# Optimization experiments

Measured on AMD Instinct MI355X. Metric: run time of the kernel, lower is better.

The kernel has to match this reference:

```python
import jax, jax.numpy as jnp
from jax import lax
import numpy as np

D_MODEL = 1024
BATCH = 8
SEQ = 2048
DEPTH = 1

MEM_LEN = 256
HEAD_DIM = 64
NSA_HEADS = 16
NSA_KV_GROUPS = 4
NSA_HPG = NSA_HEADS // NSA_KV_GROUPS
CMP_LEN = 32
CMP_STRIDE = 16
CMP_HIDDEN = 256
SEL_BLOCK = 64
SEL_TOPK = 8
WINDOW = 512
Q_BLOCK = 128
ROPE_THETA = 500000.0
ROPE_DIM = HEAD_DIM // 4
RNN_WIDTH = D_MODEL
RNN_BLOCKS = 16
RNN_BLOCK_DIM = RNN_WIDTH // RNN_BLOCKS
CONV_WIDTH = 4
RGLRU_C = 8.0
XATTN_HEADS = 4
XATTN_WIDTH = XATTN_HEADS * HEAD_DIM
D_FF = 4 * D_MODEL
N_BRANCHES = 3
RMS_EPS = 1e-6

NSA_Q = NSA_HEADS * HEAD_DIM
NSA_KV = NSA_KV_GROUPS * HEAD_DIM
NSA_GATES = NSA_HEADS * 3
IN_WIDTHS = (NSA_Q, NSA_KV, NSA_KV, NSA_KV, NSA_KV, NSA_KV, NSA_KV, NSA_GATES,
             RNN_WIDTH, RNN_WIDTH, XATTN_WIDTH, N_BRANCHES * D_MODEL)
D_IN = sum(IN_WIDTHS)


def rms_norm(x, g):
    xf = x.astype(jnp.float32)
    y = xf * lax.rsqrt(jnp.mean(xf * xf, axis=-1, keepdims=True) + RMS_EPS)
    return (y * g.astype(jnp.float32)).astype(x.dtype)


def masked_softmax(s, mask):
    s = jnp.where(mask, s.astype(jnp.float32), -jnp.inf)
    m = jnp.max(s, axis=-1, keepdims=True)
    m = jnp.where(jnp.isfinite(m), m, 0.0)
    e = jnp.exp(s - m)
    return e / jnp.maximum(jnp.sum(e, axis=-1, keepdims=True), 1e-30)


def rope_tables(pos):
    inv = 1.0 / (ROPE_THETA ** (jnp.arange(0, ROPE_DIM, 2, dtype=jnp.float32) / ROPE_DIM))
    ang = pos.astype(jnp.float32)[:, None] * inv[None, :]
    return jnp.cos(ang), jnp.sin(ang)


def apply_partial_rope(x, cos, sin):
    half = ROPE_DIM // 2
    xf = x.astype(jnp.float32)
    x1 = xf[..., :half]
    x2 = xf[..., half:ROPE_DIM]
    out = jnp.concatenate([x1 * cos - x2 * sin, x2 * cos + x1 * sin, xf[..., ROPE_DIM:]], axis=-1)
    return out.astype(x.dtype)


def cmp_to_sel_weights(n_cmp, n_sel):
    c0 = np.arange(n_cmp)[:, None] * CMP_STRIDE
    s0 = np.arange(n_sel)[None, :] * SEL_BLOCK
    ov = np.clip(np.minimum(c0 + CMP_LEN, s0 + SEL_BLOCK) - np.maximum(c0, s0), 0, None)
    return (ov / CMP_LEN).astype(np.float32)


def compress_blocks(kv, pos_emb, w1, w2):
    B, G, S, hd = kv.shape
    n_cmp = (S - CMP_LEN) // CMP_STRIDE + 1
    idx = jnp.arange(n_cmp)[:, None] * CMP_STRIDE + jnp.arange(CMP_LEN)[None, :]
    blocks = kv[:, :, idx, :] + pos_emb
    flat = blocks.reshape(B, G, n_cmp, CMP_LEN * hd)
    return jax.nn.gelu(flat @ w1) @ w2


def nsa_mixer(q, k_c, v_c, k_s, v_s, k_w, v_w, gates):
    B, G, Hg, S, hd = q.shape
    n_cmp = k_c.shape[2]
    n_sel = S // SEL_BLOCK
    n_top = min(SEL_TOPK, n_sel)
    nq = S // Q_BLOCK
    scale = HEAD_DIM ** -0.5
    c2s = jnp.asarray(cmp_to_sel_weights(n_cmp, n_sel))
    cmp_end = jnp.arange(n_cmp) * CMP_STRIDE + (CMP_LEN - 1)
    ks_blocks = k_s.reshape(B, G, n_sel, SEL_BLOCK, hd)
    vs_blocks = v_s.reshape(B, G, n_sel, SEL_BLOCK, hd)
    kw_pad = jnp.pad(k_w, ((0, 0), (0, 0), (WINDOW, 0), (0, 0)))
    vw_pad = jnp.pad(v_w, ((0, 0), (0, 0), (WINDOW, 0), (0, 0)))
    bi = jnp.arange(B)[:, None, None, None]
    gi = jnp.arange(G)[None, :, None, None]
    blk_ids = jnp.arange(n_sel)

    def block(args):
        i, q_b, g_b = args
        t = i * Q_BLOCK + jnp.arange(Q_BLOCK)
        s_c = jnp.einsum('bghqd,bgnd->bghqn', q_b, k_c) * scale
        p_c = masked_softmax(s_c, cmp_end[None, :] <= t[:, None])
        o_c = jnp.einsum('bghqn,bgnd->bghqd', p_c.astype(q_b.dtype), v_c)
        imp = jnp.einsum('bghqn,ns->bgqs', p_c, c2s)
        cur = (t // SEL_BLOCK)[:, None]
        forced = (blk_ids == 0) | (blk_ids == cur) | (blk_ids == cur - 1)
        future = blk_ids * SEL_BLOCK > t[:, None]
        imp = jnp.where(forced, jnp.inf, jnp.where(future, -jnp.inf, imp))
        _, idx = lax.top_k(imp, n_top)
        k_g = ks_blocks[bi, gi, idx]
        v_g = vs_blocks[bi, gi, idx]
        key_pos = (idx[..., None] * SEL_BLOCK + jnp.arange(SEL_BLOCK)).reshape(B, G, 1, Q_BLOCK, n_top * SEL_BLOCK)
        s_s = jnp.einsum('bghqd,bgqkld->bghqkl', q_b, k_g).reshape(B, G, Hg, Q_BLOCK, n_top * SEL_BLOCK) * scale
        p_s = masked_softmax(s_s, key_pos <= t[:, None])
        o_s = jnp.einsum('bghqkl,bgqkld->bghqd',
                         p_s.astype(q_b.dtype).reshape(B, G, Hg, Q_BLOCK, n_top, SEL_BLOCK), v_g)
        start = i * Q_BLOCK
        k_b = lax.dynamic_slice_in_dim(kw_pad, start, Q_BLOCK + WINDOW, axis=2)
        v_b = lax.dynamic_slice_in_dim(vw_pad, start, Q_BLOCK + WINDOW, axis=2)
        w_pos = start - WINDOW + jnp.arange(Q_BLOCK + WINDOW)
        mask_w = (w_pos[None, :] <= t[:, None]) & (w_pos[None, :] > t[:, None] - WINDOW)
        s_w = jnp.einsum('bghqd,bgkd->bghqk', q_b, k_b) * scale
        p_w = masked_softmax(s_w, mask_w)
        o_w = jnp.einsum('bghqk,bgkd->bghqd', p_w.astype(q_b.dtype), v_b)
        return g_b[..., 0:1] * o_c + g_b[..., 1:2] * o_s + g_b[..., 2:3] * o_w

    q_blocks = jnp.moveaxis(q.reshape(B, G, Hg, nq, Q_BLOCK, hd), 3, 0)
    g_blocks = jnp.moveaxis(gates.reshape(B, G, Hg, nq, Q_BLOCK, 3), 3, 0)
    out = lax.map(block, (jnp.arange(nq), q_blocks, g_blocks))
    out = jnp.moveaxis(out, 0, 3).reshape(B, G, Hg, S, hd)
    return out.transpose(0, 3, 1, 2, 4).reshape(B, S, G * Hg * hd)


def causal_depthwise_conv(x, w, b):
    S = x.shape[1]
    xp = jnp.pad(x, ((0, 0), (CONV_WIDTH - 1, 0), (0, 0)))
    y = b
    for k in range(CONV_WIDTH):
        y = y + xp[:, k:k + S, :] * w[k]
    return y


def rg_lru(xr, w_a, b_a, w_i, b_i, lam):
    B, S, C = xr.shape
    xb = xr.reshape(B, S, RNN_BLOCKS, RNN_BLOCK_DIM)
    r = jax.nn.sigmoid(jnp.einsum('bsnk,nkj->bsnj', xb, w_a).reshape(B, S, C) + b_a)
    gi = jax.nn.sigmoid(jnp.einsum('bsnk,nkj->bsnj', xb, w_i).reshape(B, S, C) + b_i)
    log_a = -RGLRU_C * r.astype(jnp.float32) * jax.nn.softplus(-lam.astype(jnp.float32))
    a = jnp.exp(log_a)
    mult = jnp.sqrt(-jnp.expm1(2.0 * log_a))
    u = mult * (gi * xr).astype(jnp.float32)

    def combine(c1, c2):
        a1, b1 = c1
        a2, b2 = c2
        return a1 * a2, a2 * b1 + b2

    _, h = lax.associative_scan(combine, (a, u), axis=1)
    return h.astype(xr.dtype)


def cross_attention(q_x, mem, g_mem, w_mem_kv, w_xo):
    B, S, _ = q_x.shape
    M = mem.shape[1]
    q = q_x.reshape(B, S, XATTN_HEADS, HEAD_DIM)
    kv = (rms_norm(mem, g_mem) @ w_mem_kv).reshape(B, M, 2, XATTN_HEADS, HEAD_DIM)
    s = jnp.einsum('bshd,bmhd->bhsm', q, kv[:, :, 0]) * (HEAD_DIM ** -0.5)
    p = jax.nn.softmax(s.astype(jnp.float32), axis=-1).astype(q.dtype)
    o = jnp.einsum('bhsm,bmhd->bshd', p, kv[:, :, 1]).reshape(B, S, XATTN_WIDTH)
    return o @ w_xo


def setup_inputs(seed: int = 0) -> dict:
    key = jax.random.key(seed)
    ks = jax.random.split(key, 32)
    L = DEPTH

    def nrm(k, shape, fan_in):
        return jax.random.normal(k, shape, jnp.float32) * (fan_in ** -0.5)

    def gain(k, shape):
        return 1.0 + 0.02 * jax.random.normal(k, shape, jnp.float32)

    def small(k, shape):
        return 0.02 * jax.random.normal(k, shape, jnp.float32)

    u = jax.random.uniform(ks[20], (L, RNN_WIDTH), jnp.float32, 0.9, 0.999) ** (1.0 / RGLRU_C)
    rg_lambda = jnp.log(u) - jnp.log1p(-u)
    return {
        "x": jax.random.normal(ks[0], (BATCH, SEQ, D_MODEL), jnp.float32),
        "mem": jax.random.normal(ks[1], (BATCH, MEM_LEN, D_MODEL), jnp.float32),
        "g_mix": gain(ks[2], (L, D_MODEL)),
        "w_in": nrm(ks[3], (L, D_MODEL, D_IN), D_MODEL),
        "cmp_pos_k": small(ks[4], (L, CMP_LEN, HEAD_DIM)),
        "cmp_pos_v": small(ks[5], (L, CMP_LEN, HEAD_DIM)),
        "w_cmp_k1": nrm(ks[6], (L, CMP_LEN * HEAD_DIM, CMP_HIDDEN), CMP_LEN * HEAD_DIM),
        "w_cmp_k2": nrm(ks[7], (L, CMP_HIDDEN, HEAD_DIM), CMP_HIDDEN),
        "w_cmp_v1": nrm(ks[8], (L, CMP_LEN * HEAD_DIM, CMP_HIDDEN), CMP_LEN * HEAD_DIM),
        "w_cmp_v2": nrm(ks[9], (L, CMP_HIDDEN, HEAD_DIM), CMP_HIDDEN),
        "conv_w": nrm(ks[10], (L, CONV_WIDTH, RNN_WIDTH), CONV_WIDTH),
        "conv_b": small(ks[11], (L, RNN_WIDTH)),
        "w_rg_a": nrm(ks[12], (L, RNN_BLOCKS, RNN_BLOCK_DIM, RNN_BLOCK_DIM), RNN_BLOCK_DIM),
        "b_rg_a": small(ks[13], (L, RNN_WIDTH)),
        "w_rg_i": nrm(ks[14], (L, RNN_BLOCKS, RNN_BLOCK_DIM, RNN_BLOCK_DIM), RNN_BLOCK_DIM),
        "b_rg_i": small(ks[15], (L, RNN_WIDTH)),
        "rg_lambda": rg_lambda,
        "g_mem": gain(ks[16], (L, D_MODEL)),
        "w_mem_kv": nrm(ks[17], (L, D_MODEL, 2 * XATTN_WIDTH), D_MODEL),
        "w_xo": nrm(ks[18], (L, XATTN_WIDTH, D_MODEL), XATTN_WIDTH),
        "w_o": nrm(ks[19], (L, D_MODEL, D_MODEL), D_MODEL),
        "g_mlp": gain(ks[21], (L, D_MODEL)),
        "w_up": nrm(ks[22], (L, D_MODEL, D_FF), D_MODEL),
        "w_down": nrm(ks[23], (L, D_FF, D_MODEL), D_FF),
        "g_final": gain(ks[24], (D_MODEL,)),
    }


def reference(x, mem, g_mix, w_in, cmp_pos_k, cmp_pos_v, w_cmp_k1, w_cmp_k2, w_cmp_v1, w_cmp_v2,
              conv_w, conv_b, w_rg_a, b_rg_a, w_rg_i, b_rg_i, rg_lambda, g_mem, w_mem_kv, w_xo,
              w_o, g_mlp, w_up, w_down, g_final):
    B, S, D = x.shape
    G, Hg, hd = NSA_KV_GROUPS, NSA_HPG, HEAD_DIM
    offsets = np.cumsum(IN_WIDTHS)[:-1].tolist()
    cos, sin = rope_tables(jnp.arange(S))
    n_cmp = (S - CMP_LEN) // CMP_STRIDE + 1
    cos_c, sin_c = rope_tables(jnp.arange(n_cmp) * CMP_STRIDE + (CMP_LEN - 1))

    def to_groups(t):
        return t.reshape(B, S, G, hd).transpose(0, 2, 1, 3)

    h = x
    for l in range(DEPTH):
        u = rms_norm(h, g_mix[l])
        z = u @ w_in[l]
        (q_n, kc_raw, vc_raw, k_s, v_s, k_w, v_w, nsa_g,
         x_rnn, g_rnn, q_x, merge_g) = jnp.split(z, offsets, axis=-1)

        q = q_n.reshape(B, S, G, Hg, hd).transpose(0, 2, 3, 1, 4)
        q = apply_partial_rope(q, cos, sin)
        k_s = apply_partial_rope(to_groups(k_s), cos, sin)
        k_w = apply_partial_rope(to_groups(k_w), cos, sin)
        k_c = compress_blocks(to_groups(kc_raw), cmp_pos_k[l], w_cmp_k1[l], w_cmp_k2[l])
        k_c = apply_partial_rope(k_c, cos_c, sin_c)
        v_c = compress_blocks(to_groups(vc_raw), cmp_pos_v[l], w_cmp_v1[l], w_cmp_v2[l])
# ... rest of the reference not shown
```

## Files before the change

kernel.hip:

```cpp
#include <hip/hip_runtime.h>
#include <hip/hip_cooperative_groups.h>
#include <cstdint>
#include <cstdio>
namespace cg = cooperative_groups;

#ifndef MULTI
#define MULTI 0
#endif

typedef unsigned short bf16_t;
typedef short bf16x8 __attribute__((ext_vector_type(8)));
typedef float f32x4 __attribute__((ext_vector_type(4)));
typedef __bf16 bfv2 __attribute__((ext_vector_type(2)));
typedef float f32x2 __attribute__((ext_vector_type(2)));
typedef unsigned u32x4 __attribute__((ext_vector_type(4)));
typedef unsigned u32x2 __attribute__((ext_vector_type(2)));
#define DEV __device__ __forceinline__
DEV int opaque_tid() { int t = threadIdx.x & 255; asm volatile("" : "+v"(t)); return t; }
DEV int opaque_tid512() { int t = threadIdx.x; asm volatile("" : "+v"(t)); return t; }
#define MFMA16(a, b, c) __builtin_amdgcn_mfma_f32_16x16x32_bf16((a), (b), (c), 0, 0, 0)

constexpr int T = 16384, S = 2048;
constexpr int ZW = 4480;
constexpr int C_Q = 0, C_KC = 1024, C_VC = 1280, C_KS = 1536, C_KW = 1792, C_XR = 2048, C_GR = 3072, C_QX = 4096, C_G = 4352;
// ... 428 lines not shown
                bf16_t* dst = (u.pn == 17) ? VST : VWT;
                const int c = (col0 & 255) + 4 * fq, b = row >> 11, t = row & 2047;
#pragma unroll
                for (int j = 0; j < 4; ++j) { const int cc = c + j; dst[((size_t)((b * 4 + (cc >> 6)) * 64 + (cc & 63))) * S + t] = f2bf(a[j]); }
            } else {
                const bool rope = (col0 < 1024 || (col0 >= 1536 && col0 < 2048)) && ((col0 & 63) == 0);
                if (rope) {
                    const int t = row & 2047, i0 = 4 * (fq & 1);
                    const float4 cs = *(const float4*)(ropec + t * 8 + i0), sn = *(const float4*)(ropes + t * 8 + i0);
                    const float c4[4] = {cs.x, cs.y, cs.z, cs.w}, s4[4] = {sn.x, sn.y, sn.z, sn.w};
#pragma unroll
                    for (int j = 0; j < 4; ++j) {
                        const float pr = __shfl_xor(a[j], 32);
                        a[j] = (fq & 2) ? (a[j] * c4[j] + pr * s4[j]) : (a[j] * c4[j] - pr * s4[j]);
                    }
                }
                int zc0 = col0;
                if (col0 >= 4864) {
                    zc0 = col0 - 512;
#pragma unroll
                    for (int j = 0; j < 4; ++j) a[j] = sigm(a[j]);
                }
                if (zc0 < ZW) *(uint2*)(ZA + (size_t)row * ZW + zc0 + 4 * fq) = pk4(a);
            }
        }
    }
};
struct PEpiHid {
    PG8_EPI_HEAD
    bf16_t *HK, *HV; const float* pb;
    DEV void operator()(const f32x4 (&acc)[2][2][4][2], const pg8::Unit& u, int wr, int wc, int fr, int fq) const {
        asm volatile("" : "+v"(fr), "+v"(fq));
        bf16_t* H = u.pn ? HV : HK;
        PG8_FOR_TILES {
            const int r = u.pm * 256 + ai * 128 + wr * 64 + m * 16 + fr, c = bj * 128 + wc * 32 + n * 16 + 4 * fq;
            float4 bb = *(const float4*)(pb + (u.pn * 8) * 256 + c);
#pragma unroll
            for (int kc = 1; kc < 8; ++kc) { const float4 t4 = *(const float4*)(pb + (u.pn * 8 + kc) * 256 + c); bb.x += t4.x; bb.y += t4.y; bb.z += t4.z; bb.w += t4.w; }
            f32x4 a = acc[ai][bj][m][n];
            a[0] = gelu_t(a[0] + bb.x); a[1] = gelu_t(a[1] + bb.y); a[2] = gelu_t(a[2] + bb.z); a[3] = gelu_t(a[3] + bb.w);
            if (r < NCROWS) *(uint2*)(H + (size_t)r * 256 + c) = pk4(a);
        }
    }
};
struct PEpiMemKV {
    PG8_EPI_HEAD
    bf16_t *MK, *MVT;
    DEV void operator()(const f32x4 (&acc)[2][2][4][2], const pg8::Unit& u, int wr, int wc, int fr, int fq) const {
        asm volatile("" : "+v"(fr), "+v"(fq));
        PG8_FOR_TILES {
            const int r = u.pm * 256 + ai * 128 + wr * 64 + m * 16 + fr, c = u.pn * 256 + bj * 128 + wc * 32 + n * 16 + 4 * fq;
            const int b = r >> 8, mm = r & 255;
            const f32x4 a = acc[ai][bj][m][n];
            if (u.pn == 0) { const int h = (c >> 6) & 3, d = c & 63; *(uint2*)(MK + ((size_t)(b * 4 + h) * 256 + mm) * 64 + d) = pk4(a); }
            else {
#pragma unroll
                for (int j = 0; j < 4; ++j) { const int cc = c + j, h = (cc >> 6) & 3, d = cc & 63; MVT[((size_t)(b * 4 + h) * 64 + d) * 256 + mm] = f2bf(a[j]); }
            }
        }
    }
};
template <int ACT>
struct PEpiBf {
    PG8_EPI_HEAD
    bf16_t* O; int ldo;
    DEV void operator()(const f32x4 (&acc)[2][2][4][2], const pg8::Unit& u, int wr, int wc, int fr, int fq) const {
        asm volatile("" : "+v"(fr), "+v"(fq));
        PG8_FOR_TILES {
            const int r = u.pm * 256 + ai * 128 + wr * 64 + m * 16 + fr, c = u.pn * 256 + bj * 128 + wc * 32 + n * 16 + 4 * fq;
            f32x4 a = acc[ai][bj][m][n];
            if (ACT == 1) {
#pragma unroll
                for (int j = 0; j < 4; ++j) { const float v = fmaxf(a[j], 0.f); a[j] = v * v; }
            }
            *(uint2*)(O + (size_t)r * ldo + c) = pk4(a);
        }
    }
};
struct PEpiRes {
    PG8_EPI_HEAD
    const float* R; float* O;
    DEV void operator()(const f32x4 (&acc)[2][2][4][2], const pg8::Unit& u, int wr, int wc, int fr, int fq) const {
        asm volatile("" : "+v"(fr), "+v"(fq));
        PG8_FOR_TILES {
            const size_t o = (size_t)(u.pm * 256 + ai * 128 + wr * 64 + m * 16 + fr) * 1024 + u.pn * 256 + bj * 128 + wc * 32 + n * 16 + 4 * fq;
            const f32x4 r = *(const f32x4*)(R + o);
            *(f32x4*)(O + o) = r + acc[ai][bj][m][n];
        }
    }
};
struct PEpiMerge {
    PG8_EPI_HEAD
    const bf16_t *ZA, *YX; bf16_t* Y;
    DEV void operator()(const f32x4 (&acc)[2][2][4][2], const pg8::Unit& u, int wr, int wc, int fr, int fq) const {
        asm volatile("" : "+v"(fr), "+v"(fq));
        const int ch = u.pn * 64 + wc * 16 + 4 * fq;
#pragma unroll
        for (int ai = 0; ai < 2; ++ai)
#pragma unroll
            for (int m = 0; m < 4; ++m) {
                const size_t row = (size_t)(u.pm * 256 + ai * 128 + wr * 64 + m * 16 + fr);
                const uint2 a = *(const uint2*)(ZA + row * ZW + C_Q + ch), b = *(const uint2*)(ZA + row * ZW + C_GR + ch), c = *(const uint2*)(YX + row * 1024 + ch);
                const f32x4 g0 = acc[ai][0][m][0], g1 = acc[ai][0][m][1], g2 = acc[ai][1][m][0];
                f32x4 y;
                y[0] = sigm(g0[0]) * lo_f(a.x) + sigm(g1[0]) * lo_f(b.x) + sigm(g2[0]) * lo_f(c.x);
                y[1] = sigm(g0[1]) * hi_f(a.x) + sigm(g1[1]) * hi_f(b.x) + sigm(g2[1]) * hi_f(c.x);
                y[2] = sigm(g0[2]) * lo_f(a.y) + sigm(g1[2]) * lo_f(b.y) + sigm(g2[2]) * lo_f(c.y);
                y[3] = sigm(g0[3]) * hi_f(a.y) + sigm(g1[3]) * hi_f(b.y) + sigm(g2[3]) * hi_f(c.y);
                *(uint2*)(Y + row * 1024 + ch) = pk4(y);
            }
    }
};

DEV bool tile_map(int idx, int NT, int& pm, int& pn) {
    const int x = idx & 7, pl = (idx >> 3) & 3, pmid = (idx >> 5) & 7, st = idx >> 8;
    pm = pmid * 8 + x;
    pn = st * 4 + pl;
    return pn < NT;
}
DEV int tile_count(int NT) { return ((NT + 3) / 4) * 256; }

DEV void cmp2_job(const Params& P, int job) {
    char* aux = (char*)P.out;
    const int lane = threadIdx.x & 63, w = (threadIdx.x & 255) >> 6;
    const int wj = job * 4 + w;
    const int which = wj >= NCROWS ? 1 : 0;
    const int r = wj - which * NCROWS;
    const int bg = r / NCMP, n = r - bg * NCMP;
    const bf16_t* hid = (const bf16_t*)(aux + (which ? O_HIDV : O_HIDK)) + (size_t)r * 256;
    const float* w2 = which ? P.wv2 : P.wk2;
    float acc = 0.f;
#pragma unroll 8
    for (int k = 0; k < 256; ++k) acc += bf2f(hid[k]) * w2[k * 64 + lane];
    if (!which) {
        const int pos = 16 * n + 31, i = lane & 7;
        const float cs = ((const float*)(aux + O_ROPEC))[pos * 8 + i], sn = ((const float*)(aux + O_ROPES))[pos * 8 + i];
        const float pr = __shfl_xor(acc, 8);
        float o = acc;
        if (lane < 16) o = (lane & 8) ? (acc * cs + pr * sn) : (acc * cs - pr * sn);
        bf16_t* KC = (bf16_t*)(aux + O_KC);
        KC[((size_t)bg * 128 + n) * 64 + lane] = f2bf(o);
        if (n == NCMP - 1) KC[((size_t)bg * 128 + 127) * 64 + lane] = 0;
    } else {
        bf16_t* VCT = (bf16_t*)(aux + O_VCT);
        VCT[((size_t)bg * 64 + lane) * 128 + n] = f2bf(acc);
        if (n == NCMP - 1) VCT[((size_t)bg * 64 + lane) * 128 + 127] = 0;
    }
}

DEV void rnn_job(const Params& P, int job, char* smem, bool dry) {
    char* aux = (char*)P.out;
    bf16_t* ZA = (bf16_t*)(P.ws + W_ZA);
    const int b = job >> 6, n = (job >> 2) & 15, ct = job & 3;
    bf16_t* sX = (bf16_t*)smem;
    float* sXf = (float*)(smem + 9216);
    float* sCw = (float*)(smem + 9216 + 16640);
    float* sSum = (float*)(smem + 9216 + 16640 + 1280);
    bf16_t* sRaw = (bf16_t*)(smem + 9216 + 16640 + 1280 + 2048);
    const int tid = opaque_tid(), w = tid >> 6, lane = tid & 63, fr = lane & 15, fq = lane >> 4;
    const bf16_t* WAT = (const bf16_t*)(aux + O_WAT) + n * 4096;
    const bf16_t* WIT = (const bf16_t*)(aux + O_WIT) + n * 4096;
    bf16x8 wa[2], wi[2];
#pragma unroll
    for (int ks = 0; ks < 2; ++ks) {
        wa[ks] = *(const bf16x8*)(WAT + (16 * ct + fr) * 64 + 32 * ks + 8 * fq);
        wi[ks] = *(const bf16x8*)(WIT + (16 * ct + fr) * 64 + 32 * ks + 8 * fq);
    }
    const int c = n * 64 + 16 * ct + fr;
    const float ba = P.b_a[c], bi = P.b_i[c], cl = -8.0f * log1pf(__expf(-P.lam[c]));
    float carry = 0.f;
    __syncthreads();
    for (int i = tid; i < 320; i += 256) sCw[i] = (i < 256) ? P.conv_w[(i >> 6) * 1024 + n * 64 + (i & 63)] : P.conv_b[n * 64 + (i & 63)];
    const int lt = tid >> 2, cg = (tid & 3) * 16;
    const bf16_t* xbase = ZA + (size_t)(b * S) * ZW + C_XR + n * 64 + cg;
    bf16_t* sRaw2 = sRaw + 67 * 72;
    u32x4 xm0, xm1, xh0 = {0u, 0u, 0u, 0u}, xh1 = {0u, 0u, 0u, 0u};
    { const u32x4* xp = (const u32x4*)(xbase + (size_t)lt * ZW); xm0 = xp[0]; xm1 = xp[1]; }
    *(u32x4*)(sRaw + (lt + 3) * 72 + cg) = xm0; *(u32x4*)(sRaw + (lt + 3) * 72 + cg + 8) = xm1;
    if (tid < 12) { *(u32x4*)(sRaw + lt * 72 + cg) = xh0; *(u32x4*)(sRaw + lt * 72 + cg + 8) = xh1; }
    { const u32x4* xp = (const u32x4*)(xbase + (size_t)(64 + lt) * ZW); xm0 = xp[0]; xm1 = xp[1];
      if (tid < 12) { const u32x4* hp = (const u32x4*)(xbase + (size_t)(61 + lt) * ZW); xh0 = hp[0]; xh1 = hp[1]; } }
    __syncthreads();
#pragma unroll 1
    for (int chunk = 0; chunk < 32; ++chunk) {
        const int tc = chunk * 64;
        const bf16_t* rawc = (chunk & 1) ? sRaw2 : sRaw;
        bf16_t* rawn = (chunk & 1) ? sRaw : sRaw2;
        bf16_t gv[4];
#pragma unroll
        for (int j = 0; j < 4; ++j) gv[j] = ZA[(size_t)(b * S + tc + 16 * w + 4 * fq + j) * ZW + C_GR + n * 64 + 16 * ct + fr];
        {
            float xv[16];
#pragma unroll
            for (int e4 = 0; e4 < 4; ++e4) { const float4 bb = *(const float4*)(sCw + 256 + cg + 4 * e4); xv[4 * e4] = bb.x; xv[4 * e4 + 1] = bb.y; xv[4 * e4 + 2] = bb.z; xv[4 * e4 + 3] = bb.w; }
#pragma unroll
            for (int k = 0; k < 4; ++k) {
                const u32x4 v0 = *(const u32x4*)(rawc + (lt + k) * 72 + cg), v1 = *(const u32x4*)(rawc + (lt + k) * 72 + cg + 8);
                const unsigned u[8] = {v0.x, v0.y, v0.z, v0.w, v1.x, v1.y, v1.z, v1.w};
#pragma unroll
                for (int e4 = 0; e4 < 4; ++e4) {
                    const float4 wv = *(const float4*)(sCw + k * 64 + cg + 4 * e4);
                    xv[4 * e4] += wv.x * lo_f(u[2 * e4]);
                    xv[4 * e4 + 1] += wv.y * hi_f(u[2 * e4]);
                    xv[4 * e4 + 2] += wv.z * lo_f(u[2 * e4 + 1]);
                    xv[4 * e4 + 3] += wv.w * hi_f(u[2 * e4 + 1]);
                }
            }
            if ((tid & 3) == ct) {
#pragma unroll
                for (int e = 0; e < 16; ++e) sXf[lt * 17 + e] = xv[e];
            }
            u32x4 o0 = {pk2(xv[0], xv[1]), pk2(xv[2], xv[3]), pk2(xv[4], xv[5]), pk2(xv[6], xv[7])};
            u32x4 o1 = {pk2(xv[8], xv[9]), pk2(xv[10], xv[11]), pk2(xv[12], xv[13]), pk2(xv[14], xv[15])};
            *(u32x4*)(sX + lt * 72 + cg) = o0;
            *(u32x4*)(sX + lt * 72 + cg + 8) = o1;
        }
        __syncthreads();
        f32x4 R = (f32x4){0.f, 0.f, 0.f, 0.f}, I = (f32x4){0.f, 0.f, 0.f, 0.f};
#pragma unroll
        for (int ks = 0; ks < 2; ++ks) {
            const bf16x8 af = *(const bf16x8*)(sX + (16 * w + fr) * 72 + 32 * ks + 8 * fq);
            R = MFMA16(af, wa[ks], R); I = MFMA16(af, wi[ks], I);
        }
        if (chunk + 1 < 32) {
            *(u32x4*)(rawn + (lt + 3) * 72 + cg) = xm0; *(u32x4*)(rawn + (lt + 3) * 72 + cg + 8) = xm1;
            if (tid < 12) { *(u32x4*)(rawn + lt * 72 + cg) = xh0; *(u32x4*)(rawn + lt * 72 + cg + 8) = xh1; }
        }
        float hl[4], pc[4];
        float h = 0.f, pcum = 1.f;
#pragma unroll
        for (int j = 0; j < 4; ++j) {
            const float xcv = sXf[(16 * w + 4 * fq + j) * 17 + fr];
            const float rg = sigm(R[j] + ba), gi = sigm(I[j] + bi);
            const float la = rg * cl;
            const float a_ = __expf(la);
            const float mult = sqrtf(fmaxf(1.f - a_ * a_, 0.f));
            const float u = mult * gi * xcv;
            h = a_ * h + u; pcum *= a_;
            hl[j] = h; pc[j] = pcum;
        }
        float A = pcum, H = h;
        float A1 = __shfl_up(A, 16), H1 = __shfl_up(H, 16);
        if (fq >= 1) { H = A * H1 + H; A = A * A1; }
        float A2 = __shfl_up(A, 32), H2 = __shfl_up(H, 32);
        if (fq >= 2) { H = A * H2 + H; A = A * A2; }
        float Ax = __shfl_up(A, 16), Hx = __shfl_up(H, 16);
        const float Ae = fq == 0 ? 1.f : Ax, He = fq == 0 ? 0.f : Hx;
        if (fq == 3) { sSum[w * 16 + fr] = A; sSum[64 + w * 16 + fr] = H; }
        __syncthreads();
        if (chunk + 2 < 32) {
            const u32x4* xp = (const u32x4*)(xbase + (size_t)(tc + 128 + lt) * ZW); xm0 = xp[0]; xm1 = xp[1];
            if (tid < 12) { const u32x4* hp = (const u32x4*)(xbase + (size_t)(tc + 125 + lt) * ZW); xh0 = hp[0]; xh1 = hp[1]; }
        }
        float cin = carry, mycin = 0.f;
#pragma unroll
        for (int ww = 0; ww < 4; ++ww) {
            if (ww == w) mycin = cin;
            cin = sSum[ww * 16 + fr] * cin + sSum[64 + ww * 16 + fr];
        }
        carry = cin;
        const float sq = Ae * mycin + He;
#pragma unroll
        for (int j = 0; j < 4; ++j) {
            const float hfin = hl[j] + pc[j] * sq;
            const size_t grow = (size_t)(b * S + tc + 16 * w + 4 * fq + j);
            bf16_t* op = dry ? ((bf16_t*)(P.ws + W_YX) + grow * 1024 + n * 64 + 16 * ct + fr) : (ZA + grow * ZW + C_GR + n * 64 + 16 * ct + fr);
            *op = f2bf(gelu_t(bf2f(gv[j])) * hfin);
        }
    }
}

constexpr float EXPC = 0.125f * 1.4426950408889634f;
struct AttnAcc { f32x4 o[4][2]; float m[2], l[2]; };
DEV void attn_init(AttnAcc& a) {
#pragma unroll
    for (int d = 0; d < 4; ++d)
#pragma unroll
        for (int q = 0; q < 2; ++q) a.o[d][q] = (f32x4){0.f, 0.f, 0.f, 0.f};
    a.m[0] = a.m[1] = -INFINITY; a.l[0] = a.l[1] = 0.f;
}
DEV bf16x8 mk8(unsigned a, unsigned b, unsigned c, unsigned d) { u32x4 u = {a, b, c, d}; return __builtin_bit_cast(bf16x8, u); }

template <class MF>
DEV void attn_step(const bf16_t* sK, const bf16_t* sVt, int vstride, const bf16x8 (&qf)[2][2], AttnAcc& st, const MF& mf, int fr, int fq) {
    f32x4 s[4][2];
#pragma unroll
    for (int kt = 0; kt < 4; ++kt) {
        s[kt][0] = (f32x4){0.f, 0.f, 0.f, 0.f}; s[kt][1] = (f32x4){0.f, 0.f, 0.f, 0.f};
#pragma unroll
        for (int ks = 0; ks < 2; ++ks) {
            const bf16x8 kf = *(const bf16x8*)(sK + (16 * kt + fr) * 80 + 32 * ks + 8 * fq);
            s[kt][0] = MFMA16(kf, qf[0][ks], s[kt][0]);
            s[kt][1] = MFMA16(kf, qf[1][ks], s[kt][1]);
        }
    }
#pragma unroll
    for (int qt = 0; qt < 2; ++qt) {
        float ps = 0.f;
#pragma unroll
        for (int kt = 0; kt < 4; ++kt)
#pragma unroll
            for (int j = 0; j < 4; ++j) {
                const float p = mf(qt, 16 * kt + 4 * fq + j) ? __builtin_amdgcn_exp2f(s[kt][qt][j] * EXPC) : 0.f;
                s[kt][qt][j] = p; ps += p;
            }
        st.l[qt] += ps;
    }
#pragma unroll
    for (int ks = 0; ks < 2; ++ks) {
        bf16x8 pf[2];
#pragma unroll
        for (int qt = 0; qt < 2; ++qt)
            pf[qt] = mk8(pk2(s[2 * ks][qt][0], s[2 * ks][qt][1]), pk2(s[2 * ks][qt][2], s[2 * ks][qt][3]),
                         pk2(s[2 * ks + 1][qt][0], s[2 * ks + 1][qt][1]), pk2(s[2 * ks + 1][qt][2], s[2 * ks + 1][qt][3]));
#pragma unroll
        for (int dt = 0; dt < 4; ++dt) {
            const u32x2 v0 = *(const u32x2*)(sVt + (16 * dt + fr) * vstride + 32 * ks + 4 * fq);
            const u32x2 v1 = *(const u32x2*)(sVt + (16 * dt + fr) * vstride + 32 * ks + 16 + 4 * fq);
            const bf16x8 vf = mk8(v0.x, v0.y, v1.x, v1.y);
            st.o[dt][0] = MFMA16(vf, pf[0], st.o[dt][0]);
            st.o[dt][1] = MFMA16(vf, pf[1], st.o[dt][1]);
        }
    }
}
DEV void attn_step_fast(const bf16_t* sK, const bf16_t* sVt, const bf16x8 (&qf)[2][2], AttnAcc& st, const float (&bitoff)[2], int fr, int fq) {
    f32x4 s[4][2];
#pragma unroll
    for (int kt = 0; kt < 4; ++kt) {
        s[kt][0] = (f32x4){0.f, 0.f, 0.f, 0.f}; s[kt][1] = (f32x4){0.f, 0.f, 0.f, 0.f};
#pragma unroll
        for (int ks = 0; ks < 2; ++ks) {
            const bf16x8 kf = *(const bf16x8*)(sK + (16 * kt + fr) * 80 + 32 * ks + 8 * fq);
            s[kt][0] = MFMA16(kf, qf[0][ks], s[kt][0]);
            s[kt][1] = MFMA16(kf, qf[1][ks], s[kt][1]);
        }
    }
#pragma unroll
    for (int qt = 0; qt < 2; ++qt) {
        const float off = bitoff[qt];
        float ps = 0.f;
#pragma unroll
        for (int kt = 0; kt < 4; ++kt)
#pragma unroll
            for (int j = 0; j < 4; ++j) { const float p = __builtin_amdgcn_exp2f(fmaf(s[kt][qt][j], EXPC, off)); s[kt][qt][j] = p; ps += p; }
        st.l[qt] += ps;
    }
#pragma unroll
    for (int ks = 0; ks < 2; ++ks) {
        bf16x8 pf[2];
#pragma unroll
        for (int qt = 0; qt < 2; ++qt)
            pf[qt] = mk8(pk2(s[2 * ks][qt][0], s[2 * ks][qt][1]), pk2(s[2 * ks][qt][2], s[2 * ks][qt][3]),
                         pk2(s[2 * ks + 1][qt][0], s[2 * ks + 1][qt][1]), pk2(s[2 * ks + 1][qt][2], s[2 * ks + 1][qt][3]));
#pragma unroll
        for (int dt = 0; dt < 4; ++dt) {
            const u32x2 v0 = *(const u32x2*)(sVt + (16 * dt + fr) * 72 + 32 * ks + 4 * fq);
            const u32x2 v1 = *(const u32x2*)(sVt + (16 * dt + fr) * 72 + 32 * ks + 16 + 4 * fq);
            const bf16x8 vf = mk8(v0.x, v0.y, v1.x, v1.y);
            st.o[dt][0] = MFMA16(vf, pf[0], st.o[dt][0]);
            st.o[dt][1] = MFMA16(vf, pf[1], st.o[dt][1]);
        }
    }
}
template <int QT>
DEV void attn_half_fast(const bf16_t* sK, const bf16_t* sVt, const bf16x8 (&qf)[2][2], AttnAcc& st, float bitoff, int fr, int fq) {
    f32x4 s[4];
#pragma unroll
    for (int kt = 0; kt < 4; ++kt) {
        s[kt] = (f32x4){0.f, 0.f, 0.f, 0.f};
#pragma unroll
        for (int ks = 0; ks < 2; ++ks) {
            const bf16x8 kf = *(const bf16x8*)(sK + (16 * kt + fr) * 80 + 32 * ks + 8 * fq);
            s[kt] = MFMA16(kf, qf[QT][ks], s[kt]);
        }
    }
    const float off = bitoff;
    float ps = 0.f;
#pragma unroll
    for (int kt = 0; kt < 4; ++kt)
#pragma unroll
        for (int j = 0; j < 4; ++j) { const float p = __builtin_amdgcn_exp2f(fmaf(s[kt][j], EXPC, off)); s[kt][j] = p; ps += p; }
    st.l[QT] += ps;
#pragma unroll
    for (int ks = 0; ks < 2; ++ks) {
        const bf16x8 pf = mk8(pk2(s[2 * ks][0], s[2 * ks][1]), pk2(s[2 * ks][2], s[2 * ks][3]), pk2(s[2 * ks + 1][0], s[2 * ks + 1][1]), pk2(s[2 * ks + 1][2], s[2 * ks + 1][3]));
#pragma unroll
        for (int dt = 0; dt < 4; ++dt) {
            const u32x2 v0 = *(const u32x2*)(sVt + (16 * dt + fr) * 72 + 32 * ks + 4 * fq);
            const u32x2 v1 = *(const u32x2*)(sVt + (16 * dt + fr) * 72 + 32 * ks + 16 + 4 * fq);
            st.o[dt][QT] = MFMA16(mk8(v0.x, v0.y, v1.x, v1.y), pf, st.o[dt][QT]);
        }
    }
}
DEV void attn_fold_out(bf16_t* const (&op)[2], const AttnAcc& st, const float (&gate)[2]) {
#pragma unroll
    for (int qt = 0; qt < 2; ++qt) {
        float l = st.l[qt];
        l += __shfl_xor(l, 16); l += __shfl_xor(l, 32);
        const float sc = gate[qt] * __builtin_amdgcn_rcpf(fmaxf(l, 1e-30f));
#pragma unroll
        for (int dt = 0; dt < 4; ++dt) {
            const uint2 pv = *(const uint2*)(op[qt] + 16 * dt);
            f32x4 r = st.o[dt][qt] * sc;
            r[0] += lo_f(pv.x); r[1] += hi_f(pv.x); r[2] += lo_f(pv.y); r[3] += hi_f(pv.y);
            *(uint2*)(op[qt] + 16 * dt) = make_uint2(pk2(r[0], r[1]), pk2(r[2], r[3]));
// ... 472 lines not shown
```

Before: 1.173 ms.

## Share RG-LRU conv staging across two 256-thread sub-blocks in a 512-thread block

```diff
diff --git a/kernel.hip b/kernel.hip
--- a/kernel.hip
+++ b/kernel.hip
@@ -604,12 +604,15 @@
     char* aux = (char*)P.out;
     bf16_t* ZA = (bf16_t*)(P.ws + W_ZA);
     const int b = job >> 6, n = (job >> 2) & 15, ct = job & 3;
-    bf16_t* sX = (bf16_t*)smem;
-    float* sXf = (float*)(smem + 9216);
-    float* sCw = (float*)(smem + 9216 + 16640);
-    float* sSum = (float*)(smem + 9216 + 16640 + 1280);
-    bf16_t* sRaw = (bf16_t*)(smem + 9216 + 16640 + 1280 + 2048);
-    const int tid = opaque_tid(), w = tid >> 6, lane = tid & 63, fr = lane & 15, fq = lane >> 4;
+    const int t512 = opaque_tid512(), sub = t512 >> 8;
+    char* sh = smem - sub * 56320;
+    bf16_t* sX = (bf16_t*)sh;
+    float* sCw = (float*)(sh + 9216);
+    bf16_t* sRaw = (bf16_t*)(sh + 10496);
+    bf16_t* sRaw2 = sRaw + 67 * 72;
+    float* sXf = (float*)(smem + 32768);
+    float* sSum = (float*)(smem + 37120);
+    const int tid = t512 & 255, w = tid >> 6, lane = tid & 63, fr = lane & 15, fq = lane >> 4;
     const bf16_t* WAT = (const bf16_t*)(aux + O_WAT) + n * 4096;
     const bf16_t* WIT = (const bf16_t*)(aux + O_WIT) + n * 4096;
     bf16x8 wa[2], wi[2];
@@ -622,16 +625,17 @@
     const float ba = P.b_a[c], bi = P.b_i[c], cl = -8.0f * log1pf(__expf(-P.lam[c]));
     float carry = 0.f;
     __syncthreads();
-    for (int i = tid; i < 320; i += 256) sCw[i] = (i < 256) ? P.conv_w[(i >> 6) * 1024 + n * 64 + (i & 63)] : P.conv_b[n * 64 + (i & 63)];
-    const int lt = tid >> 2, cg = (tid & 3) * 16;
-    const bf16_t* xbase = ZA + (size_t)(b * S) * ZW + C_XR + n * 64 + cg;
-    bf16_t* sRaw2 = sRaw + 67 * 72;
-    u32x4 xm0, xm1, xh0 = {0u, 0u, 0u, 0u}, xh1 = {0u, 0u, 0u, 0u};
-    { const u32x4* xp = (const u32x4*)(xbase + (size_t)lt * ZW); xm0 = xp[0]; xm1 = xp[1]; }
-    *(u32x4*)(sRaw + (lt + 3) * 72 + cg) = xm0; *(u32x4*)(sRaw + (lt + 3) * 72 + cg + 8) = xm1;
-    if (tid < 12) { *(u32x4*)(sRaw + lt * 72 + cg) = xh0; *(u32x4*)(sRaw + lt * 72 + cg + 8) = xh1; }
-    { const u32x4* xp = (const u32x4*)(xbase + (size_t)(64 + lt) * ZW); xm0 = xp[0]; xm1 = xp[1];
-      if (tid < 12) { const u32x4* hp = (const u32x4*)(xbase + (size_t)(61 + lt) * ZW); xh0 = hp[0]; xh1 = hp[1]; } }
+    for (int i = t512; i < 320; i += 512) sCw[i] = (i < 256) ? P.conv_w[(i >> 6) * 1024 + n * 64 + (i & 63)] : P.conv_b[n * 64 + (i & 63)];
+    const int lt = t512 >> 3, c8 = (t512 & 7) * 8;
+    const int dct = (c8 >> 4) - (ct & ~1);
+    float* sXfT = (float*)(sh + (dct == 1 ? 56320 : 0) + 32768);
+    const bf16_t* xbase = ZA + (size_t)(b * S) * ZW + C_XR + n * 64 + c8;
+    u32x4 xm, xh = {0u, 0u, 0u, 0u};
+    xm = *(const u32x4*)(xbase + (size_t)lt * ZW);
+    *(u32x4*)(sRaw + (lt + 3) * 72 + c8) = xm;
+    if (t512 < 24) *(u32x4*)(sRaw + lt * 72 + c8) = xh;
+    xm = *(const u32x4*)(xbase + (size_t)(64 + lt) * ZW);
+    if (t512 < 24) xh = *(const u32x4*)(xbase + (size_t)(61 + lt) * ZW);
     __syncthreads();
 #pragma unroll 1
     for (int chunk = 0; chunk < 32; ++chunk) {
@@ -642,30 +646,22 @@
 #pragma unroll
         for (int j = 0; j < 4; ++j) gv[j] = ZA[(size_t)(b * S + tc + 16 * w + 4 * fq + j) * ZW + C_GR + n * 64 + 16 * ct + fr];
         {
-            float xv[16];
-#pragma unroll
-            for (int e4 = 0; e4 < 4; ++e4) { const float4 bb = *(const float4*)(sCw + 256 + cg + 4 * e4); xv[4 * e4] = bb.x; xv[4 * e4 + 1] = bb.y; xv[4 * e4 + 2] = bb.z; xv[4 * e4 + 3] = bb.w; }
+            float xv[8];
+            { const float4 b0 = *(const float4*)(sCw + 256 + c8), b1 = *(const float4*)(sCw + 256 + c8 + 4);
+              xv[0] = b0.x; xv[1] = b0.y; xv[2] = b0.z; xv[3] = b0.w; xv[4] = b1.x; xv[5] = b1.y; xv[6] = b1.z; xv[7] = b1.w; }
 #pragma unroll
             for (int k = 0; k < 4; ++k) {
-                const u32x4 v0 = *(const u32x4*)(rawc + (lt + k) * 72 + cg), v1 = *(const u32x4*)(rawc + (lt + k) * 72 + cg + 8);
-                const unsigned u[8] = {v0.x, v0.y, v0.z, v0.w, v1.x, v1.y, v1.z, v1.w};
-#pragma unroll
-                for (int e4 = 0; e4 < 4; ++e4) {
-                    const float4 wv = *(const float4*)(sCw + k * 64 + cg + 4 * e4);
-                    xv[4 * e4] += wv.x * lo_f(u[2 * e4]);
-                    xv[4 * e4 + 1] += wv.y * hi_f(u[2 * e4]);
-                    xv[4 * e4 + 2] += wv.z * lo_f(u[2 * e4 + 1]);
-                    xv[4 * e4 + 3] += wv.w * hi_f(u[2 * e4 + 1]);
-                }
-            }
-            if ((tid & 3) == ct) {
-#pragma unroll
-                for (int e = 0; e < 16; ++e) sXf[lt * 17 + e] = xv[e];
+                const u32x4 v = *(const u32x4*)(rawc + (lt + k) * 72 + c8);
+                const float4 w0 = *(const float4*)(sCw + k * 64 + c8), w1 = *(const float4*)(sCw + k * 64 + c8 + 4);
+                xv[0] += w0.x * lo_f(v.x); xv[1] += w0.y * hi_f(v.x); xv[2] += w0.z * lo_f(v.y); xv[3] += w0.w * hi_f(v.y);
+                xv[4] += w1.x * lo_f(v.z); xv[5] += w1.y * hi_f(v.z); xv[6] += w1.z * lo_f(v.w); xv[7] += w1.w * hi_f(v.w);
+            }
+            if (dct == 0 || dct == 1) {
+#pragma unroll
+                for (int e = 0; e < 8; ++e) sXfT[lt * 17 + (c8 & 15) + e] = xv[e];
             }
             u32x4 o0 = {pk2(xv[0], xv[1]), pk2(xv[2], xv[3]), pk2(xv[4], xv[5]), pk2(xv[6], xv[7])};
-            u32x4 o1 = {pk2(xv[8], xv[9]), pk2(xv[10], xv[11]), pk2(xv[12], xv[13]), pk2(xv[14], xv[15])};
-            *(u32x4*)(sX + lt * 72 + cg) = o0;
-            *(u32x4*)(sX + lt * 72 + cg + 8) = o1;
+            *(u32x4*)(sX + lt * 72 + c8) = o0;
         }
         __syncthreads();
         f32x4 R = (f32x4){0.f, 0.f, 0.f, 0.f}, I = (f32x4){0.f, 0.f, 0.f, 0.f};
@@ -675,8 +671,8 @@
             R = MFMA16(af, wa[ks], R); I = MFMA16(af, wi[ks], I);
         }
         if (chunk + 1 < 32) {
-            *(u32x4*)(rawn + (lt + 3) * 72 + cg) = xm0; *(u32x4*)(rawn + (lt + 3) * 72 + cg + 8) = xm1;
-            if (tid < 12) { *(u32x4*)(rawn + lt * 72 + cg) = xh0; *(u32x4*)(rawn + lt * 72 + cg + 8) = xh1; }
+            *(u32x4*)(rawn + (lt + 3) * 72 + c8) = xm;
+            if (t512 < 24) *(u32x4*)(rawn + lt * 72 + c8) = xh;
         }
         float hl[4], pc[4];
         float h = 0.f, pcum = 1.f;
@@ -701,8 +697,8 @@
         if (fq == 3) { sSum[w * 16 + fr] = A; sSum[64 + w * 16 + fr] = H; }
         __syncthreads();
         if (chunk + 2 < 32) {
-            const u32x4* xp = (const u32x4*)(xbase + (size_t)(tc + 128 + lt) * ZW); xm0 = xp[0]; xm1 = xp[1];
-            if (tid < 12) { const u32x4* hp = (const u32x4*)(xbase + (size_t)(tc + 125 + lt) * ZW); xh0 = hp[0]; xh1 = hp[1]; }
+            xm = *(const u32x4*)(xbase + (size_t)(tc + 128 + lt) * ZW);
+            if (t512 < 24) xh = *(const u32x4*)(xbase + (size_t)(tc + 125 + lt) * ZW);
         }
         float cin = carry, mycin = 0.f;
 #pragma unroll
```

Result: no change. 1.161 ms (-1.0%).
